# Kernel optimization log

Hardware: AMD Instinct MI355X
Metric: run time of the kernel (lower is better)

Reference implementation:

```python
"""One inference step (DEPTH layers) of a hybrid chunk-causal streaming encoder.

Per layer: h = RMSNorm(x); ONE combined input projection h @ w_in whose columns are split among
  * head group A (Conformer convolution module, 512 channels): GLU -> causal depthwise conv (width 31)
    -> LayerNorm over channels -> swish
  * head group B (differential attention, 4 heads, q/k head dim 64 per map, value dim 128):
    softmax(q1 k1^T + bias) - lambda * softmax(q2 k2^T + bias) over the block-causal chunk mask,
    T5 relative-position bias (32 buckets, table shared by all layers), per-head RMSNorm * (1 - lambda_init)
  outputs concatenated over groups -> ONE output projection -> residual add;
then h2 = RMSNorm(x); PEER product-key single-neuron expert retrieval (16384 experts, 8 heads, top-16)
-> residual add. A final RMSNorm closes the trunk.

Inputs:
  x_prompt   (BATCH, SEQ, D_MODEL)            first SEQ frames of BATCH new streams (positions 0..SEQ-1)
  x_sample   (DEC_BATCH, DEC_SEQ, D_MODEL)    next frames of DEC_BATCH running streams (positions PAST_LEN..)
  cache_k    (DEPTH, DEC_BATCH, PAST_LEN, N_HEADS, 2, HEAD_DIM)  cached k1/k2 rows
  cache_v    (DEPTH, DEC_BATCH, PAST_LEN, N_HEADS, V_DIM)        cached value rows
  state_conv (DEPTH, DEC_BATCH, CONV_WIDTH-1, C_CONV)            last GLU outputs feeding the depthwise conv
  + weights.
Returns the tuple
  (y_prompt  (BATCH, SEQ, D_MODEL),
   y_sample  (DEC_BATCH, DEC_SEQ, D_MODEL),
   k_prompt  (DEPTH, BATCH, SEQ, N_HEADS, 2, HEAD_DIM),
   v_prompt  (DEPTH, BATCH, SEQ, N_HEADS, V_DIM),
   conv_prompt (DEPTH, BATCH, CONV_WIDTH-1, C_CONV),
   k_sample  (DEPTH, DEC_BATCH, DEC_SEQ, N_HEADS, 2, HEAD_DIM),
   v_sample  (DEPTH, DEC_BATCH, DEC_SEQ, N_HEADS, V_DIM),
   conv_sample (DEPTH, DEC_BATCH, CONV_WIDTH-1, C_CONV)).
"""
import math
import jax, jax.numpy as jnp
from jax import lax

D_MODEL = 1024
BATCH = 16
SEQ = 2048
DEPTH = 1
DEC_BATCH = 8
DEC_SEQ = 64
PAST_LEN = 2048

CHUNK = 64
D_MIX = D_MODEL
C_CONV = D_MIX // 2
CONV_WIDTH = 31
N_HEADS = 4
HEAD_DIM = (D_MIX - C_CONV) // (2 * N_HEADS)
V_DIM = 2 * HEAD_DIM
QK_WIDTH = N_HEADS * 2 * HEAD_DIM
ATTN_WIDTH = N_HEADS * V_DIM
D_IN = 2 * C_CONV + 2 * QK_WIDTH + ATTN_WIDTH
N_BUCKETS = 32
MAX_DISTANCE = 128
Q_BLOCK = 128
N_KEYS = 128
N_EXPERTS = N_KEYS * N_KEYS
R_HEADS = 8
TOPK = 16
D_QUERY = 256
D_HALF = D_QUERY // 2
PEER_BLOCK = 128
EPS = 1e-6
NEG = -1e30


def _lambda_init(layer):
    return 0.8 - 0.6 * math.exp(-0.3 * layer)


def _rmsnorm(x, g):
    xf = x.astype(jnp.float32)
    y = xf * lax.rsqrt(jnp.mean(xf * xf, axis=-1, keepdims=True) + EPS)
    return (y * g.astype(jnp.float32)).astype(x.dtype)


def _rel_bucket(rel):
    nb = N_BUCKETS // 2
    max_exact = nb // 2
    ret = jnp.where(rel > 0, nb, 0)
    n = jnp.abs(rel)
    nf = jnp.maximum(n, 1).astype(jnp.float32)
    large = max_exact + (jnp.log(nf / max_exact) / math.log(MAX_DISTANCE / max_exact)
                         * (nb - max_exact)).astype(jnp.int32)
    large = jnp.minimum(large, nb - 1)
    return ret + jnp.where(n < max_exact, n, large)


def _project(x, g_mix, w_in):
    B, S, _ = x.shape
    z = _rmsnorm(x, g_mix) @ w_in
    glu_in, q, k, v = jnp.split(z, [2 * C_CONV, 2 * C_CONV + QK_WIDTH, 2 * C_CONV + 2 * QK_WIDTH], axis=-1)
    a = glu_in[..., :C_CONV] * jax.nn.sigmoid(glu_in[..., C_CONV:])
    q = q.reshape(B, S, N_HEADS, 2, HEAD_DIM)
    k = k.reshape(B, S, N_HEADS, 2, HEAD_DIM)
    v = v.reshape(B, S, N_HEADS, V_DIM)
    return a, q, k, v


def _conv_branch(a, left, conv_w, conv_b, ln_g, ln_b):
    padded = jnp.concatenate([left, a], axis=1)
    y = lax.conv_general_dilated(padded, conv_w[:, None, :], window_strides=(1,), padding='VALID',
                                 dimension_numbers=('NWC', 'WIO', 'NWC'), feature_group_count=C_CONV)
    yf = (y + conv_b).astype(jnp.float32)
    mu = jnp.mean(yf, axis=-1, keepdims=True)
    var = jnp.mean((yf - mu) ** 2, axis=-1, keepdims=True)
    yn = (yf - mu) * lax.rsqrt(var + EPS) * ln_g.astype(jnp.float32) + ln_b.astype(jnp.float32)
    return jax.nn.silu(yn).astype(a.dtype), padded[:, -(CONV_WIDTH - 1):]


def _diff_attn(q, k, v, q_pos, k_pos, rel_bias, lam):
    logits = jnp.einsum('bqhmd,bkhmd->bhmqk', q, k).astype(jnp.float32) * (HEAD_DIM ** -0.5)
    bias = jnp.moveaxis(rel_bias[_rel_bucket(k_pos[None, :] - q_pos[:, None])].astype(jnp.float32), -1, 0)
    logits = logits + bias[None, :, None]
    mask = (k_pos[None, :] // CHUNK) <= (q_pos[:, None] // CHUNK)
    p = jax.nn.softmax(jnp.where(mask, logits, NEG), axis=-1)
    attn = p[:, :, 0] - lam * p[:, :, 1]
    return jnp.einsum('bhqk,bkhe->bqhe', attn.astype(v.dtype), v)


def _subln(o, g, lambda_init):
    of = o.astype(jnp.float32)
    y = of * lax.rsqrt(jnp.mean(of * of, axis=-1, keepdims=True) + EPS) * g.astype(jnp.float32)
    y = y * (1.0 - lambda_init)
    B, S = o.shape[:2]
    return y.reshape(B, S, ATTN_WIDTH).astype(o.dtype)


def _peer(h, w_query, sub_keys, peer_u, peer_v):
    B, S, D = h.shape
    T = B * S
    n_blk = -(-T // PEER_BLOCK)
    flat = jnp.pad(h.reshape(T, D), ((0, n_blk * PEER_BLOCK - T), (0, 0))).reshape(n_blk, PEER_BLOCK, D)

    def one_block(xb):
        q = (xb @ w_query).reshape(PEER_BLOCK, R_HEADS, 2, D_HALF)
        s = jnp.einsum('trpd,rpnd->trpn', q, sub_keys).astype(jnp.float32)
        s_top, i_top = lax.top_k(s, TOPK)
        cand = s_top[:, :, 0, :, None] + s_top[:, :, 1, None, :]
        cand_idx = i_top[:, :, 0, :, None] * N_KEYS + i_top[:, :, 1, None, :]
        best, pos = lax.top_k(cand.reshape(PEER_BLOCK, R_HEADS, TOPK * TOPK), TOPK)
        idx = jnp.take_along_axis(cand_idx.reshape(PEER_BLOCK, R_HEADS, TOPK * TOPK), pos, axis=-1)
        gate = jax.nn.softmax(best, axis=-1)
        act = jax.nn.gelu(jnp.einsum('trkd,td->trk', peer_u[idx], xb).astype(jnp.float32), approximate=False)
        coef = (gate * act).astype(xb.dtype)
        return jnp.einsum('trk,trkd->td', coef, peer_v[idx])

    out = lax.map(one_block, flat)
    return out.reshape(n_blk * PEER_BLOCK, D)[:T].reshape(B, S, D)


def setup_inputs(seed: int = 0) -> dict:
    key = jax.random.key(seed)
    ks = jax.random.split(key, 24)
    nrm = lambda k, shape, s: jax.random.normal(k, shape, jnp.float32) * s
    return {
        "x_prompt": nrm(ks[0], (BATCH, SEQ, D_MODEL), 1.0),
        "x_sample": nrm(ks[1], (DEC_BATCH, DEC_SEQ, D_MODEL), 1.0),
        "cache_k": nrm(ks[2], (DEPTH, DEC_BATCH, PAST_LEN, N_HEADS, 2, HEAD_DIM), 1.0),
        "cache_v": nrm(ks[3], (DEPTH, DEC_BATCH, PAST_LEN, N_HEADS, V_DIM), 1.0),
        "state_conv": nrm(ks[4], (DEPTH, DEC_BATCH, CONV_WIDTH - 1, C_CONV), 0.5),
        "g_mix": 1.0 + nrm(ks[5], (DEPTH, D_MODEL), 0.02),
        "w_in": nrm(ks[6], (DEPTH, D_MODEL, D_IN), D_MODEL ** -0.5),
        "conv_w": nrm(ks[7], (DEPTH, CONV_WIDTH, C_CONV), CONV_WIDTH ** -0.5),
        "conv_b": nrm(ks[8], (DEPTH, C_CONV), 0.02),
        "conv_ln_g": 1.0 + nrm(ks[9], (DEPTH, C_CONV), 0.02),
        "conv_ln_b": nrm(ks[10], (DEPTH, C_CONV), 0.02),
        "lambda_q1": nrm(ks[11], (DEPTH, HEAD_DIM), 0.1),
        "lambda_k1": nrm(ks[12], (DEPTH, HEAD_DIM), 0.1),
        "lambda_q2": nrm(ks[13], (DEPTH, HEAD_DIM), 0.1),
        "lambda_k2": nrm(ks[14], (DEPTH, HEAD_DIM), 0.1),
        "subln_g": 1.0 + nrm(ks[15], (DEPTH, V_DIM), 0.02),
        "rel_bias": nrm(ks[16], (N_BUCKETS, N_HEADS), 0.5),
        "w_out": nrm(ks[17], (DEPTH, D_MIX, D_MODEL), D_MIX ** -0.5),
        "g_ffn": 1.0 + nrm(ks[18], (DEPTH, D_MODEL), 0.02),
        "w_query": nrm(ks[19], (DEPTH, D_MODEL, R_HEADS * D_QUERY), D_MODEL ** -0.5),
        "sub_keys": nrm(ks[20], (DEPTH, R_HEADS, 2, N_KEYS, D_HALF), D_HALF ** -0.5),
        "peer_u": nrm(ks[21], (DEPTH, N_EXPERTS, D_MODEL), D_MODEL ** -0.5),
        "peer_v": nrm(ks[22], (DEPTH, N_EXPERTS, D_MODEL), 0.25),
        "g_final": 1.0 + nrm(ks[23], (D_MODEL,), 0.02),
    }


def reference(x_prompt, x_sample, cache_k, cache_v, state_conv, g_mix, w_in, conv_w, conv_b,
              conv_ln_g, conv_ln_b, lambda_q1, lambda_k1, lambda_q2, lambda_k2, subln_g, rel_bias,
              w_out, g_ffn, w_query, sub_keys, peer_u, peer_v, g_final):
    B, S, _ = x_prompt.shape
    Bd, Sd, _ = x_sample.shape
    past = cache_k.shape[2]
    pos_p = jnp.arange(S, dtype=jnp.int32)
    pos_s = past + jnp.arange(Sd, dtype=jnp.int32)
    pos_all = jnp.arange(past + Sd, dtype=jnp.int32)

    xp, xs = x_prompt, x_sample
    kp_l, vp_l, cp_l, ks_l, vs_l, cs_l = [], [], [], [], [], []
    for l in range(DEPTH):
        lam_init = _lambda_init(l)
        lam = (jnp.exp(jnp.sum(lambda_q1[l].astype(jnp.float32) * lambda_k1[l].astype(jnp.float32)))
               - jnp.exp(jnp.sum(lambda_q2[l].astype(jnp.float32) * lambda_k2[l].astype(jnp.float32)))
               + lam_init)

        a_p, q_p, k_p, v_p = _project(xp, g_mix[l], w_in[l])
        zero_left = jnp.zeros((B, CONV_WIDTH - 1, C_CONV), a_p.dtype)
        conv_p, tail_p = _conv_branch(a_p, zero_left, conv_w[l], conv_b[l], conv_ln_g[l], conv_ln_b[l])
        outs = []
        for start in range(0, S, Q_BLOCK):
            stop = start + Q_BLOCK
            outs.append(_diff_attn(q_p[:, start:stop], k_p[:, :stop], v_p[:, :stop],
                                   pos_p[start:stop], pos_p[:stop], rel_bias, lam))
        att_p = _subln(jnp.concatenate(outs, axis=1), subln_g[l], lam_init)
        xp = xp + jnp.concatenate([conv_p, att_p], axis=-1) @ w_out[l]
        xp = xp + _peer(_rmsnorm(xp, g_ffn[l]), w_query[l], sub_keys[l], peer_u[l], peer_v[l])

        a_s, q_s, k_s, v_s = _project(xs, g_mix[l], w_in[l])
        conv_s, tail_s = _conv_branch(a_s, state_conv[l], conv_w[l], conv_b[l], conv_ln_g[l], conv_ln_b[l])
        keys = jnp.concatenate([cache_k[l], k_s], axis=1)
        vals = jnp.concatenate([cache_v[l], v_s], axis=1)
        att_s = _subln(_diff_attn(q_s, keys, vals, pos_s, pos_all, rel_bias, lam), subln_g[l], lam_init)
        xs = xs + jnp.concatenate([conv_s, att_s], axis=-1) @ w_out[l]
        xs = xs + _peer(_rmsnorm(xs, g_ffn[l]), w_query[l], sub_keys[l], peer_u[l], peer_v[l])

        kp_l.append(k_p); vp_l.append(v_p); cp_l.append(tail_p)
        ks_l.append(k_s); vs_l.append(v_s); cs_l.append(tail_s)

    y_prompt = _rmsnorm(xp, g_final)
    y_sample = _rmsnorm(xs, g_final)
    return (y_prompt, y_sample, jnp.stack(kp_l), jnp.stack(vp_l), jnp.stack(cp_l),
            jnp.stack(ks_l), jnp.stack(vs_l), jnp.stack(cs_l))
```

## Files before the change

kernel.hip:

```cpp
#include <hip/hip_runtime.h>
#include <hip/hip_cooperative_groups.h>
#include <cstdio>
#include <cstdint>
#include <cmath>
namespace cg = cooperative_groups;
#define CE_(a, b) do { const float t_ = fmaxf(a, b); b = fminf(a, b); a = t_; } while (0)
#define SORT16_DESC(V, O) do { CE_(V[(O)+0], V[(O)+1]); CE_(V[(O)+2], V[(O)+3]); CE_(V[(O)+0], V[(O)+2]); CE_(V[(O)+1], V[(O)+3]); CE_(V[(O)+1], V[(O)+2]); CE_(V[(O)+4], V[(O)+5]); CE_(V[(O)+6], V[(O)+7]); CE_(V[(O)+4], V[(O)+6]); CE_(V[(O)+5], V[(O)+7]); CE_(V[(O)+5], V[(O)+6]); CE_(V[(O)+0], V[(O)+4]); CE_(V[(O)+2], V[(O)+6]); CE_(V[(O)+2], V[(O)+4]); CE_(V[(O)+1], V[(O)+5]); CE_(V[(O)+3], V[(O)+7]); CE_(V[(O)+3], V[(O)+5]); CE_(V[(O)+1], V[(O)+2]); CE_(V[(O)+3], V[(O)+4]); CE_(V[(O)+5], V[(O)+6]); CE_(V[(O)+8], V[(O)+9]); CE_(V[(O)+10], V[(O)+11]); CE_(V[(O)+8], V[(O)+10]); CE_(V[(O)+9], V[(O)+11]); CE_(V[(O)+9], V[(O)+10]); CE_(V[(O)+12], V[(O)+13]); CE_(V[(O)+14], V[(O)+15]); CE_(V[(O)+12], V[(O)+14]); CE_(V[(O)+13], V[(O)+15]); CE_(V[(O)+13], V[(O)+14]); CE_(V[(O)+8], V[(O)+12]); CE_(V[(O)+10], V[(O)+14]); CE_(V[(O)+10], V[(O)+12]); CE_(V[(O)+9], V[(O)+13]); CE_(V[(O)+11], V[(O)+15]); CE_(V[(O)+11], V[(O)+13]); CE_(V[(O)+9], V[(O)+10]); CE_(V[(O)+11], V[(O)+12]); CE_(V[(O)+13], V[(O)+14]); CE_(V[(O)+0], V[(O)+8]); CE_(V[(O)+4], V[(O)+12]); CE_(V[(O)+4], V[(O)+8]); CE_(V[(O)+2], V[(O)+10]); CE_(V[(O)+6], V[(O)+14]); CE_(V[(O)+6], V[(O)+10]); CE_(V[(O)+2], V[(O)+4]); CE_(V[(O)+6], V[(O)+8]); CE_(V[(O)+10], V[(O)+12]); CE_(V[(O)+1], V[(O)+9]); CE_(V[(O)+5], V[(O)+13]); CE_(V[(O)+5], V[(O)+9]); CE_(V[(O)+3], V[(O)+11]); CE_(V[(O)+7], V[(O)+15]); CE_(V[(O)+7], V[(O)+11]); CE_(V[(O)+3], V[(O)+5]); CE_(V[(O)+7], V[(O)+9]); CE_(V[(O)+11], V[(O)+13]); CE_(V[(O)+1], V[(O)+2]); CE_(V[(O)+3], V[(O)+4]); CE_(V[(O)+5], V[(O)+6]); CE_(V[(O)+7], V[(O)+8]); CE_(V[(O)+9], V[(O)+10]); CE_(V[(O)+11], V[(O)+12]); CE_(V[(O)+13], V[(O)+14]); } while (0)
#define BITONIC16_DESC(V, O) do { CE_(V[(O)+0], V[(O)+8]); CE_(V[(O)+1], V[(O)+9]); CE_(V[(O)+2], V[(O)+10]); CE_(V[(O)+3], V[(O)+11]); CE_(V[(O)+4], V[(O)+12]); CE_(V[(O)+5], V[(O)+13]); CE_(V[(O)+6], V[(O)+14]); CE_(V[(O)+7], V[(O)+15]); CE_(V[(O)+0], V[(O)+4]); CE_(V[(O)+1], V[(O)+5]); CE_(V[(O)+2], V[(O)+6]); CE_(V[(O)+3], V[(O)+7]); CE_(V[(O)+8], V[(O)+12]); CE_(V[(O)+9], V[(O)+13]); CE_(V[(O)+10], V[(O)+14]); CE_(V[(O)+11], V[(O)+15]); CE_(V[(O)+0], V[(O)+2]); CE_(V[(O)+1], V[(O)+3]); CE_(V[(O)+4], V[(O)+6]); CE_(V[(O)+5], V[(O)+7]); CE_(V[(O)+8], V[(O)+10]); CE_(V[(O)+9], V[(O)+11]); CE_(V[(O)+12], V[(O)+14]); CE_(V[(O)+13], V[(O)+15]); CE_(V[(O)+0], V[(O)+1]); CE_(V[(O)+2], V[(O)+3]); CE_(V[(O)+4], V[(O)+5]); CE_(V[(O)+6], V[(O)+7]); CE_(V[(O)+8], V[(O)+9]); CE_(V[(O)+10], V[(O)+11]); CE_(V[(O)+12], V[(O)+13]); CE_(V[(O)+14], V[(O)+15]); } while (0)
namespace pg8 {
#define PG8_LAS __attribute__((address_space(3)))
typedef unsigned short bf16_t;
typedef short bf16x8 __attribute__((ext_vector_type(8)));
typedef float f32x4 __attribute__((ext_vector_type(4)));
typedef unsigned u32x4 __attribute__((ext_vector_type(4)));
constexpr int BM = 256, BK = 64, HALF = 128, HTB = HALF * BK * 2  , STAGE_BYTES = 8 * HTB, NXCD = 8, WGM = 8;

__host__ __device__ __forceinline__ int lds_byte(int r, int c) { const int st = (r >> 4) * 2 + (c >> 5), rr = r & 15, cc = c & 31, ob = rr * 64 + cc * 2; return st * 1024 + (ob ^ (((ob >> 9) & 1) << 5)); }
__host__ __device__ __forceinline__ void stage_rc(int b, int& R, int& C) { const int st = b / 1024, sb = b % 1024, swz = sb ^ (((sb >> 9) & 1) << 5); R = (st >> 1) * 16 + swz / 64; C = (st & 1) * 32 + (swz % 64) / 2; }
__host__ __device__ __forceinline__ int perm32(int rho) { const int n = rho >> 4, i = rho & 15; return 8 * (i >> 2) + 4 * n + (i & 3); }

struct Unit { int pm, pn; };
struct Gemm { const bf16_t* A; const bf16_t* Bt; int M, N, K; };

struct StaticOrder {
// ... 697 lines not shown
        u32x4 v = (u32x4){0u, 0u, 0u, 0u};
        if (sp >= 0) v = *(const u32x4*)(A + (size_t)(rbase + sp) * 512 + ch * 8);
        else if (!isp) { const float* sr = st + ((size_t)bd * 30 + (30 + sp)) * 512 + ch * 8; const f32x4 a0 = *(const f32x4*)sr, a1 = *(const f32x4*)(sr + 4);
            v.x = cvtpk(a0[0], a0[1]); v.y = cvtpk(a0[2], a0[3]); v.z = cvtpk(a1[0], a1[1]); v.w = cvtpk(a1[2], a1[3]); }
        *(LAS u32x4*)(lds + L_CA + rr * 1024 + ch * 16) = v;
    }
    __syncthreads();
    const int c0 = lane * 8;
    float bias8[8], g8[8], b8[8];
    { const f32x4 x0 = *(const f32x4*)(cb + c0), x1 = *(const f32x4*)(cb + c0 + 4), y0 = *(const f32x4*)(lg + c0), y1 = *(const f32x4*)(lg + c0 + 4), z0 = *(const f32x4*)(lb + c0), z1 = *(const f32x4*)(lb + c0 + 4);
#pragma unroll
      for (int q = 0; q < 4; ++q) { bias8[q] = x0[q]; bias8[4 + q] = x1[q]; g8[q] = y0[q]; g8[4 + q] = y1[q]; b8[q] = z0[q]; b8[4 + q] = z1[q]; } }
    for (int grp = 0; grp < 2; ++grp) {
        const int t0 = wid * 8 + grp * 4;
        float acc[4][8];
#pragma unroll
        for (int q = 0; q < 4; ++q)
#pragma unroll
            for (int c = 0; c < 8; ++c) acc[q][c] = bias8[c];
        const LAS unsigned char* ap = lds + L_CA + t0 * 1024 + lane * 16;
        const LAS unsigned char* wp = lds + L_CW + lane * 16;
#pragma unroll 1
        for (int j = 0; j < 31; ++j) {
            float w[8]; unpack8(*(const LAS u32x4*)(wp + j * 1024), w);
#pragma unroll
            for (int q = 0; q < 4; ++q) {
                float a[8]; unpack8(*(const LAS u32x4*)(ap + (j + q) * 1024), a);
#pragma unroll
                for (int c = 0; c < 8; ++c) acc[q][c] += w[c] * a[c];
            }
        }
#pragma unroll
        for (int q = 0; q < 4; ++q) {
            float sm = 0.f;
#pragma unroll
            for (int c = 0; c < 8; ++c) sm += acc[q][c];
            const float mu = wave_total(sm) * (1.f / 512.f);
            float sv = 0.f;
#pragma unroll
            for (int c = 0; c < 8; ++c) { acc[q][c] -= mu; sv += acc[q][c] * acc[q][c]; }
            const float rstd = 1.f / sqrtf(wave_total(sv) * (1.f / 512.f) + EPS);
            float y[8];
#pragma unroll
            for (int c = 0; c < 8; ++c) { y[c] = acc[q][c] * rstd * g8[c] + b8[c]; y[c] = y[c] / (1.f + __expf(-y[c])); }
            u32x4 w; w.x = cvtpk(y[0], y[1]); w.y = cvtpk(y[2], y[3]); w.z = cvtpk(y[4], y[5]); w.w = cvtpk(y[6], y[7]);
            *(u32x4*)(MIX + (size_t)(row0 + t0 + q) * 1024 + c0) = w;
        }
    }
}

constexpr int N_SAMPLE_UNITS = 32, N_PROMPT_UNITS = 1024, N_CONV_UNITS = NT / 64, N_UNITS = N_SAMPLE_UNITS + N_PROMPT_UNITS + N_CONV_UNITS;

__device__ __forceinline__ void phase2(const Params& p, LAS unsigned char* lds, int tid, int lane, int wid, int cidx, int mode) {
    LAS float* bt = (LAS float*)(lds + L_BIAS);
    for (int e = tid; e < 4 * 320; e += 512) { const int hh = e / 320, rel = (e % 320) - 256; bt[e] = (p.in[16][rel_bucket(rel) * 4 + hh] - p.in[16][15 * 4 + hh]) * LOG2E; }
    for (int c = tid; c < 31 * 64; c += 512) {
        const float* wr = p.in[7] + (size_t)c * 8; const f32x4 a0 = *(const f32x4*)wr, a1 = *(const f32x4*)(wr + 4);
        u32x4 v; v.x = cvtpk(a0[0], a0[1]); v.y = cvtpk(a0[2], a0[3]); v.z = cvtpk(a1[0], a1[1]); v.w = cvtpk(a1[2], a1[3]);
        *(LAS u32x4*)(lds + L_CW + c * 16) = v;
    }
    const float d1 = wave_sum(p.in[11][lane] * p.in[12][lane]), d2 = wave_sum(p.in[13][lane] * p.in[14][lane]);
    const float lam = expf(d1) - expf(d2) + 0.2f;
    unsigned* ctr = (unsigned*)(p.ws + WS_CTL) + 64 * cidx;
    volatile LAS unsigned* sw = (volatile LAS unsigned*)(lds + MISC_OFF);
    __syncthreads();
    for (;;) {
        __syncthreads();
        if (tid == 0) sw[0] = atomicAdd(ctr, 1u);
        __syncthreads();
        const int u = (int)sw[0];
        if (u >= N_UNITS) break;
        if (mode == 1 && u >= N_SAMPLE_UNITS + N_PROMPT_UNITS) continue;
        if (mode == 2 && u < N_SAMPLE_UNITS + N_PROMPT_UNITS) continue;
        int tid_ = tid; asm volatile("" : "+v"(tid_));
        if (u < N_SAMPLE_UNITS + N_PROMPT_UNITS) {
            const int v = u - N_SAMPLE_UNITS; const int bh = v & 63; const bool smp = u < N_SAMPLE_UNITS;
            attn_unit(p, lds, smp ? 1 : 0, smp ? (u >> 2) : (bh >> 2), smp ? (u & 3) : (bh & 3), smp ? 0 : 15 - (v >> 6), lam, tid_, tid_ & 63, wid);
        } else conv_unit(p, lds, u - N_SAMPLE_UNITS - N_PROMPT_UNITS, tid_, tid_ & 63, wid);
    }
}
}

template <class F> __device__ __forceinline__ void mini_gemm(const bf16_t* A, const bf16_t* Bt, int N, int lane, int wave, F epi) {
    const int ntasks = 16 * (N / 64), G = gridDim.x;
    const int fr = lane & 15, fq = lane >> 4;
    for (int task = wave * G + (int)blockIdx.x; task < ntasks; task += 8 * G) {
        const int rb = task & 15, cb = task >> 4;
        pg8::f32x4 acc[2][4];
#pragma unroll
        for (int m = 0; m < 2; ++m)
#pragma unroll
            for (int n = 0; n < 4; ++n) acc[m][n] = (pg8::f32x4){0.f, 0.f, 0.f, 0.f};
        const bf16_t* ap = A + (size_t)(rb * 32 + fr) * 1024 + 8 * fq;
        const bf16_t* bp = Bt + (size_t)(cb * 64 + fr) * 1024 + 8 * fq;
#pragma unroll 4
        for (int k0 = 0; k0 < 1024; k0 += 32) {
            const bf16x8 a0 = *(const bf16x8*)(ap + k0), a1 = *(const bf16x8*)(ap + 16 * 1024 + k0);
            bf16x8 b[4];
#pragma unroll
            for (int n = 0; n < 4; ++n) b[n] = *(const bf16x8*)(bp + (size_t)n * 16 * 1024 + k0);
#pragma unroll
            for (int n = 0; n < 4; ++n) { acc[0][n] = __builtin_amdgcn_mfma_f32_16x16x32_bf16(b[n], a0, acc[0][n], 0, 0, 0); acc[1][n] = __builtin_amdgcn_mfma_f32_16x16x32_bf16(b[n], a1, acc[1][n], 0, 0, 0); }
        }
#pragma unroll
        for (int m = 0; m < 2; ++m) epi(rb * 32 + 16 * m + fr, cb, fq, acc[m]);
    }
}

__device__ __forceinline__ void phase3b(const Params& p, int lane, int wave) {
    const int gw = blockIdx.x * 8 + wave, NGW = gridDim.x * 8;
    bf16_t* H2 = (bf16_t*)(p.ws + WS_H2);
    for (int m = gw; m < NT; m += 2 * NGW) { const int m2 = m + NGW < NT ? m + NGW : m; rms_row2_bf16(p.out + (size_t)m * DM, p.out + (size_t)m2 * DM, p.in[18], H2 + (size_t)m * DM, H2 + (size_t)m2 * DM, lane); }
}

constexpr int P4B_KPITCH = 272, P4B_K_BYTES = 128 * P4B_KPITCH, P4B_Q_BYTES = 32 * P4B_KPITCH;
static_assert(P4B_K_BYTES + 8 * P4B_Q_BYTES <= RING_BYTES, "P4b LDS map");
__device__ __forceinline__ void phase4b(const Params& p, LAS unsigned char* lds, int tid, int lane, int wave) {
    const bf16_t* QP = (const bf16_t*)(p.ws + WS_QP); const bf16_t* SK = (const bf16_t*)(p.ws + WS_SK);
    float* TK = (float*)(p.ws + WS_TK);
    const int r32 = lane & 31, hi = lane >> 5;
    const int G = gridDim.x;
    for (int rp = blockIdx.x & 15; rp < 16; rp += (G < 16 ? G : 16)) {
        const int nbr = (G - rp + 15) >> 4, member = (int)blockIdx.x >> 4;
        __syncthreads();
        for (int c = tid; c < 128 * 16; c += 512) { const int row = c >> 4, ch = c & 15; *(LAS u32x4*)(lds + row * P4B_KPITCH + ch * 16) = *(const u32x4*)(SK + ((size_t)rp * 128 + row) * 128 + ch * 8); }
        __syncthreads();
        LAS unsigned char* qs = lds + P4B_K_BYTES + wave * P4B_Q_BYTES;
        for (int tg = member * 8 + wave; tg < NT / 32; tg += nbr * 8) {
            const int t0 = tg * 32;
#pragma unroll
            for (int i = 0; i < 8; ++i) { const int row = 4 * i + (lane >> 4), ch = lane & 15; *(LAS u32x4*)(qs + row * P4B_KPITCH + ch * 16) = *(const u32x4*)(QP + (size_t)(t0 + row) * 2048 + rp * 128 + ch * 8); }
            bf16x8 qf[8];
#pragma unroll
            for (int s = 0; s < 8; ++s) qf[s] = *(const LAS bf16x8*)(qs + r32 * P4B_KPITCH + (2 * s + hi) * 16);
            float v[64];
#pragma unroll
            for (int mt = 0; mt < 4; ++mt) {
                f32x16 S;
#pragma unroll
                for (int r = 0; r < 16; ++r) S[r] = 0.f;
                const LAS unsigned char* kp = lds + (32 * mt + r32) * P4B_KPITCH + hi * 16;
#pragma unroll
                for (int s = 0; s < 8; ++s) S = att::mfma32(*(const LAS bf16x8*)(kp + s * 32), qf[s], S);
#pragma unroll
                for (int r = 0; r < 16; ++r) { const int n = 32 * mt + (r & 3) + 8 * (r >> 2) + 4 * hi; v[mt * 16 + r] = __uint_as_float((__float_as_uint(S[r]) & ~127u) | (unsigned)(127 - n)); }
            }
            SORT16_DESC(v, 0); SORT16_DESC(v, 16); SORT16_DESC(v, 32); SORT16_DESC(v, 48);
#pragma unroll
            for (int i = 0; i < 16; ++i) { v[i] = fmaxf(v[i], v[31 - i]); v[32 + i] = fmaxf(v[32 + i], v[63 - i]); }
            BITONIC16_DESC(v, 0); BITONIC16_DESC(v, 32);
#pragma unroll
            for (int i = 0; i < 16; ++i) v[i] = fmaxf(v[i], v[47 - i]);
            BITONIC16_DESC(v, 0);
            float w[16];
#pragma unroll
            for (int i = 0; i < 16; ++i) w[i] = fmaxf(v[i], __shfl_xor(v[15 - i], 32));
            BITONIC16_DESC(w, 0);
            if (hi == 0) {
                f32x4* dst = (f32x4*)(TK + ((size_t)(t0 + r32) * 16 + rp) * 16);
#pragma unroll
                for (int q = 0; q < 4; ++q) dst[q] = (f32x4){w[4 * q], w[4 * q + 1], w[4 * q + 2], w[4 * q + 3]};
            }
        }
    }
}

__device__ __forceinline__ void phase5a(const Params& p, int tid) {
    const float* TK = (const float*)(p.ws + WS_TK);
    int* IDX = (int*)(p.ws + WS_IDX); float* GATE = (float*)(p.ws + WS_GATE);
    const float NEG_INF = -__builtin_huge_valf();
    for (int item = blockIdx.x * 512 + tid; item < NT * 8; item += gridDim.x * 512) {
        const int tok = item >> 3, r = item & 7;
        const f32x4* pa = (const f32x4*)(TK + ((size_t)tok * 16 + 2 * r) * 16);
        float a[16], b[16]; int ia[16], ib[16];
#pragma unroll
        for (int q = 0; q < 4; ++q) { const f32x4 x = pa[q], y = pa[4 + q];
#pragma unroll
            for (int j = 0; j < 4; ++j) { a[4 * q + j] = x[j]; b[4 * q + j] = y[j]; } }
#pragma unroll
        for (int i = 0; i < 16; ++i) { const unsigned ua = __float_as_uint(a[i]), ub = __float_as_uint(b[i]); ia[i] = 127 - (int)(ua & 127u); ib[i] = 127 - (int)(ub & 127u); a[i] = __uint_as_float(ua & ~127u); b[i] = __uint_as_float(ub & ~127u); }
        float cv[50]; int cid[50];
        {
            int c = 0;
#pragma unroll
            for (int i = 0; i < 16; ++i)
#pragma unroll
                for (int j = 0; j < 16; ++j)
                    if ((i + 1) * (j + 1) <= 16) { const float s = a[i] + b[j]; cv[c] = __uint_as_float((__float_as_uint(s) & ~63u) | (unsigned)(63 - c)); cid[c] = ia[i] * 128 + ib[j]; ++c; }
        }
        float best[16]; int bid[16];
#pragma unroll
        for (int it = 0; it < 16; ++it) {
            float mx = cv[0];
#pragma unroll
            for (int c = 1; c < 50; ++c) mx = fmaxf(mx, cv[c]);
            int id = 0;
#pragma unroll
            for (int c = 0; c < 50; ++c) { const bool hit = cv[c] == mx; id = hit ? cid[c] : id; cv[c] = hit ? NEG_INF : cv[c]; }
            best[it] = __uint_as_float(__float_as_uint(mx) & ~63u); bid[it] = id;
        }
        float ssum = 0.f;
        { const f32x4* sp = (const f32x4*)((const float*)(p.ws + WS_SSQ) + (size_t)tok * 16);
#pragma unroll
          for (int q = 0; q < 4; ++q) { const f32x4 v4 = sp[q]; ssum += (v4[0] + v4[1]) + (v4[2] + v4[3]); } }
        const float rstd = 1.f / sqrtf(ssum * (1.f / DM) + EPS);
        if (r == 0) ((float*)(p.ws + WS_RSTD))[tok] = rstd;
        float e[16], sum = 0.f;
#pragma unroll
        for (int k = 0; k < 16; ++k) { e[k] = __expf((best[k] - best[0]) * rstd); sum += e[k]; }
        const float rinv = 1.f / sum;
        int* io = IDX + (size_t)tok * 128 + r * 16; float* go = GATE + (size_t)tok * 128 + r * 16;
#pragma unroll
        for (int k = 0; k < 16; ++k) { io[k] = bid[k]; go[k] = e[k] * rinv; }
    }
}

__device__ __forceinline__ float gelu_erf(float x) { return 0.5f * x * (1.f + erff(x * 0.70710678118654752f)); }
__device__ __forceinline__ void fp8x16_to_f32(const u32x4 q, float (&f)[16]) {
    const f32x2 c0 = __builtin_amdgcn_cvt_pk_f32_fp8(q.x, false), c1 = __builtin_amdgcn_cvt_pk_f32_fp8(q.x, true), c2 = __builtin_amdgcn_cvt_pk_f32_fp8(q.y, false), c3 = __builtin_amdgcn_cvt_pk_f32_fp8(q.y, true);
    const f32x2 c4 = __builtin_amdgcn_cvt_pk_f32_fp8(q.z, false), c5 = __builtin_amdgcn_cvt_pk_f32_fp8(q.z, true), c6 = __builtin_amdgcn_cvt_pk_f32_fp8(q.w, false), c7 = __builtin_amdgcn_cvt_pk_f32_fp8(q.w, true);
    f[0] = c0.x; f[1] = c0.y; f[2] = c1.x; f[3] = c1.y; f[4] = c2.x; f[5] = c2.y; f[6] = c3.x; f[7] = c3.y;
    f[8] = c4.x; f[9] = c4.y; f[10] = c5.x; f[11] = c5.y; f[12] = c6.x; f[13] = c6.y; f[14] = c7.x; f[15] = c7.y;
}
__device__ __forceinline__ void slice_group(int& x, int& gwx, int& nwx, int wave) {
    x = blockIdx.x & 7; const int nbx = ((int)gridDim.x - x + 7) >> 3; gwx = ((int)blockIdx.x >> 3) * 8 + wave; nwx = nbx * 8;
}
__device__ __forceinline__ void phase5u(const Params& p, LAS unsigned char* lds, int lane, int wave) {
    int x, gwx, nwx; slice_group(x, gwx, nwx, wave);
    const unsigned char* PU8 = p.ws + WS_PU8 + (size_t)x * 16384 * 128;
    const bf16_t* H2 = (const bf16_t*)(p.ws + WS_XG) + 128 * x;
    const int* IDX = (const int*)(p.ws + WS_IDX); float* PACT = (float*)(p.ws + WS_PACT) + (size_t)x * NT * 128;
    LAS int* l_idx = (LAS int*)(lds + wave * 512);
    const int g = lane >> 3, sub = lane & 7;
    const unsigned char* rowp = PU8 + sub * 16;
    int r_idxA = 0, r_idxB = 0;
    u32x4 hA0, hA1, hB0, hB1; hA0 = hA1 = hB0 = hB1 = (u32x4){0u, 0u, 0u, 0u};
    u32x4 qA[16], qB[16];
#define P5U_LOADIDX(T) do { if ((T) < NT) { r_idxA = IDX[(size_t)(T) * 128 + lane]; r_idxB = IDX[(size_t)(T) * 128 + 64 + lane]; } } while (0)
#define P5U_ISSUE(Q, H0, H1, T) do { if ((T) < NT) { l_idx[lane] = r_idxA; l_idx[64 + lane] = r_idxB; \
        H0 = *(const u32x4*)(H2 + (size_t)(T) * DM + 16 * sub); H1 = *(const u32x4*)(H2 + (size_t)(T) * DM + 16 * sub + 8); \
        _Pragma("unroll") for (int q_ = 0; q_ < 4; ++q_) { const u32x4 iv = *(const LAS u32x4*)(l_idx + 16 * g + 4 * q_); \
            Q[4 * q_] = *(const u32x4*)(rowp + (size_t)iv.x * 128); Q[4 * q_ + 1] = *(const u32x4*)(rowp + (size_t)iv.y * 128); \
            Q[4 * q_ + 2] = *(const u32x4*)(rowp + (size_t)iv.z * 128); Q[4 * q_ + 3] = *(const u32x4*)(rowp + (size_t)iv.w * 128); } } } while (0)
#define P5U_COMPUTE(Q, H0, H1, T) do { \
        f32x2 hf[8]; \
        hf[0] = (f32x2){bflo(H0.x), bfhi(H0.x)}; hf[1] = (f32x2){bflo(H0.y), bfhi(H0.y)}; hf[2] = (f32x2){bflo(H0.z), bfhi(H0.z)}; hf[3] = (f32x2){bflo(H0.w), bfhi(H0.w)}; \
        hf[4] = (f32x2){bflo(H1.x), bfhi(H1.x)}; hf[5] = (f32x2){bflo(H1.y), bfhi(H1.y)}; hf[6] = (f32x2){bflo(H1.z), bfhi(H1.z)}; hf[7] = (f32x2){bflo(H1.w), bfhi(H1.w)}; \
        float resA = 0.f, resB = 0.f; \
        _Pragma("unroll") for (int i = 0; i < 16; ++i) { \
            f32x2 s2 = __builtin_amdgcn_cvt_pk_f32_fp8(Q[i].x, false) * hf[0]; \
            s2 = __builtin_elementwise_fma(__builtin_amdgcn_cvt_pk_f32_fp8(Q[i].x, true), hf[1], s2); \
            s2 = __builtin_elementwise_fma(__builtin_amdgcn_cvt_pk_f32_fp8(Q[i].y, false), hf[2], s2); \
            s2 = __builtin_elementwise_fma(__builtin_amdgcn_cvt_pk_f32_fp8(Q[i].y, true), hf[3], s2); \
            s2 = __builtin_elementwise_fma(__builtin_amdgcn_cvt_pk_f32_fp8(Q[i].z, false), hf[4], s2); \
            s2 = __builtin_elementwise_fma(__builtin_amdgcn_cvt_pk_f32_fp8(Q[i].z, true), hf[5], s2); \
            s2 = __builtin_elementwise_fma(__builtin_amdgcn_cvt_pk_f32_fp8(Q[i].w, false), hf[6], s2); \
            s2 = __builtin_elementwise_fma(__builtin_amdgcn_cvt_pk_f32_fp8(Q[i].w, true), hf[7], s2); \
            float sr = s2.x + s2.y; \
            DPP_ADD(sr, 0xB1); DPP_ADD(sr, 0x4E); DPP_ADD(sr, 0x141); \
            if (i < 8) resA = (sub == i) ? sr : resA; else resB = (sub == i - 8) ? sr : resB; } \
        PACT[(size_t)(T) * 128 + 16 * g + sub] = resA; PACT[(size_t)(T) * 128 + 16 * g + 8 + sub] = resB; } while (0)
    int tok = gwx;
    P5U_LOADIDX(tok);
    P5U_ISSUE(qA, hA0, hA1, tok);
    P5U_LOADIDX(tok + nwx);
    for (; tok < NT; tok += 2 * nwx) {
        P5U_ISSUE(qB, hB0, hB1, tok + nwx);
        P5U_LOADIDX(tok + 2 * nwx);
        P5U_COMPUTE(qA, hA0, hA1, tok);
        if (tok + nwx >= NT) break;
        P5U_ISSUE(qA, hA0, hA1, tok + 2 * nwx);
        P5U_LOADIDX(tok + 3 * nwx);
        P5U_COMPUTE(qB, hB0, hB1, tok + nwx);
    }
#undef P5U_LOADIDX
#undef P5U_ISSUE
#undef P5U_COMPUTE
}
__device__ __forceinline__ void phase5c(const Params& p, int tid) {
    const float* PACT = (const float*)(p.ws + WS_PACT); const float* SCU = (const float*)(p.ws + WS_SCU); const float* SCV = (const float*)(p.ws + WS_SCV);
    const int* IDX = (const int*)(p.ws + WS_IDX); const float* GATE = (const float*)(p.ws + WS_GATE); float* COEF = (float*)(p.ws + WS_COEF); const float* RSTD = (const float*)(p.ws + WS_RSTD);
    const size_t n = (size_t)NT * 128, n4 = n / 4, stride = (size_t)gridDim.x * 512;
    for (size_t i0 = (size_t)blockIdx.x * 512 + tid; i0 < n4; i0 += 2 * stride) {
        f32x4 a[2], g[2]; u32x4 e[2]; f32x4 pa[2][8]; float rs[2];
#pragma unroll
        for (int u = 0; u < 2; ++u) {
            const size_t it = (i0 + u * stride < n4 ? i0 + u * stride : i0) * 4;
#pragma unroll
            for (int xx = 0; xx < 8; ++xx) pa[u][xx] = *(const f32x4*)(PACT + (size_t)xx * n + it);
            e[u] = *(const u32x4*)(IDX + it); g[u] = *(const f32x4*)(GATE + it); rs[u] = RSTD[it >> 7];
        }
        float su[2][4], sv[2][4];
// ... 4 lines not shown
#pragma unroll
        for (int u = 0; u < 2; ++u) {
            a[u] = ((pa[u][0] + pa[u][1]) + (pa[u][2] + pa[u][3])) + ((pa[u][4] + pa[u][5]) + (pa[u][6] + pa[u][7]));
            f32x4 c;
#pragma unroll
            for (int j = 0; j < 4; ++j) c[j] = g[u][j] * gelu_erf(a[u][j] * (rs[u] * su[u][j])) * sv[u][j];
            if (i0 + u * stride < n4) *(f32x4*)(COEF + (i0 + u * stride) * 4) = c;
        }
    }
}

constexpr int P5V_LDS_PER_WAVE = 1024 + 8 * 136 * 4;
__device__ __forceinline__ void phase5v(const Params& p, LAS unsigned char* lds, int lane, int wave) {
    int x, gwx, nwx; slice_group(x, gwx, nwx, wave);
    const unsigned char* PV8 = p.ws + WS_PV8 + (size_t)x * 16384 * 128;
    const int* IDX = (const int*)(p.ws + WS_IDX); const float* COEF = (const float*)(p.ws + WS_COEF);
    LAS int* l_idx = (LAS int*)(lds + wave * P5V_LDS_PER_WAVE); LAS float* l_cf = (LAS float*)(l_idx + 128); LAS float* red = l_cf + 128;
    const int g = lane >> 3, sub = lane & 7;
    const unsigned char* rowp = PV8 + sub * 16;
    const int c1 = 16 * (lane & 7) + (lane >> 3);
    int r_idxA = 0, r_idxB = 0; float r_cA = 0.f, r_cB = 0.f;
    u32x4 qA[16], qB[16]; f32x4 cfA[4], cfB[4]; float xA0 = 0.f, xA1 = 0.f, xB0 = 0.f, xB1 = 0.f;
#define P5V_LOADIDX(T) do { if ((T) < NT) { r_idxA = IDX[(size_t)(T) * 128 + lane]; r_idxB = IDX[(size_t)(T) * 128 + 64 + lane]; r_cA = COEF[(size_t)(T) * 128 + lane]; r_cB = COEF[(size_t)(T) * 128 + 64 + lane]; } } while (0)
#define P5V_ISSUE(Q, CF, X0, X1, T) do { if ((T) < NT) { l_idx[lane] = r_idxA; l_idx[64 + lane] = r_idxB; l_cf[lane] = r_cA; l_cf[64 + lane] = r_cB; \
        { const float* xr_ = p.out + (size_t)(T) * DM + 128 * x; X0 = xr_[c1]; X1 = xr_[c1 + 8]; } \
        _Pragma("unroll") for (int q_ = 0; q_ < 4; ++q_) { const u32x4 iv = *(const LAS u32x4*)(l_idx + 16 * g + 4 * q_); CF[q_] = *(const LAS f32x4*)(l_cf + 16 * g + 4 * q_); \
            Q[4 * q_] = *(const u32x4*)(rowp + (size_t)iv.x * 128); Q[4 * q_ + 1] = *(const u32x4*)(rowp + (size_t)iv.y * 128); \
            Q[4 * q_ + 2] = *(const u32x4*)(rowp + (size_t)iv.z * 128); Q[4 * q_ + 3] = *(const u32x4*)(rowp + (size_t)iv.w * 128); } } } while (0)
#define P5V_COMPUTE(Q, CF, X0, X1, T) do { \
        f32x2 acc[8]; \
        _Pragma("unroll") for (int j = 0; j < 8; ++j) acc[j] = (f32x2){0.f, 0.f}; \
        _Pragma("unroll") for (int i = 0; i < 16; ++i) { \
            const float cs_ = CF[i >> 2][i & 3]; const f32x2 c2 = (f32x2){cs_, cs_}; \
            acc[0] = __builtin_elementwise_fma(__builtin_amdgcn_cvt_pk_f32_fp8(Q[i].x, false), c2, acc[0]); \
            acc[1] = __builtin_elementwise_fma(__builtin_amdgcn_cvt_pk_f32_fp8(Q[i].x, true), c2, acc[1]); \
            acc[2] = __builtin_elementwise_fma(__builtin_amdgcn_cvt_pk_f32_fp8(Q[i].y, false), c2, acc[2]); \
            acc[3] = __builtin_elementwise_fma(__builtin_amdgcn_cvt_pk_f32_fp8(Q[i].y, true), c2, acc[3]); \
            acc[4] = __builtin_elementwise_fma(__builtin_amdgcn_cvt_pk_f32_fp8(Q[i].z, false), c2, acc[4]); \
            acc[5] = __builtin_elementwise_fma(__builtin_amdgcn_cvt_pk_f32_fp8(Q[i].z, true), c2, acc[5]); \
            acc[6] = __builtin_elementwise_fma(__builtin_amdgcn_cvt_pk_f32_fp8(Q[i].w, false), c2, acc[6]); \
            acc[7] = __builtin_elementwise_fma(__builtin_amdgcn_cvt_pk_f32_fp8(Q[i].w, true), c2, acc[7]); } \
        _Pragma("unroll") for (int j = 0; j < 8; ++j) { red[g * 136 + (2 * j) * 8 + sub] = acc[j].x; red[g * 136 + (2 * j + 1) * 8 + sub] = acc[j].y; } \
        float s1 = X0, s2_ = X1; \
        _Pragma("unroll") for (int gg = 0; gg < 8; ++gg) { s1 += red[gg * 136 + lane]; s2_ += red[gg * 136 + 64 + lane]; } \
        { float* xr_ = p.out + (size_t)(T) * DM + 128 * x; xr_[c1] = s1; xr_[c1 + 8] = s2_; } } while (0)
    int tok = gwx;
    P5V_LOADIDX(tok);
    P5V_ISSUE(qA, cfA, xA0, xA1, tok);
    P5V_LOADIDX(tok + nwx);
    for (; tok < NT; tok += 2 * nwx) {
        P5V_ISSUE(qB, cfB, xB0, xB1, tok + nwx);
        P5V_LOADIDX(tok + 2 * nwx);
        P5V_COMPUTE(qA, cfA, xA0, xA1, tok);
        if (tok + nwx >= NT) break;
        P5V_ISSUE(qA, cfA, xA0, xA1, tok + 2 * nwx);
        P5V_LOADIDX(tok + 3 * nwx);
        P5V_COMPUTE(qB, cfB, xB0, xB1, tok + nwx);
    }
#undef P5V_LOADIDX
#undef P5V_ISSUE
#undef P5V_COMPUTE
}

__device__ __forceinline__ void phase6(const Params& p, int lane, int wave) {
    const int gw = blockIdx.x * 8 + wave, NGW = gridDim.x * 8;
    const f32x4* gr = (const f32x4*)p.in[23] + lane;
    for (int m = gw; m < NT; m += 2 * NGW) {
        const bool two = m + NGW < NT;
        f32x4* xa = (f32x4*)(p.out + (size_t)m * DM) + lane; f32x4* xb = (f32x4*)(p.out + (size_t)(two ? m + NGW : m) * DM) + lane;
        f32x4 va[4], vb[4]; float sa = 0.f, sb = 0.f;
#pragma unroll
        for (int j = 0; j < 4; ++j) { va[j] = xa[64 * j]; vb[j] = xb[64 * j]; }
#pragma unroll
        for (int j = 0; j < 4; ++j) { sa += (va[j][0] * va[j][0] + va[j][1] * va[j][1]) + (va[j][2] * va[j][2] + va[j][3] * va[j][3]); sb += (vb[j][0] * vb[j][0] + vb[j][1] * vb[j][1]) + (vb[j][2] * vb[j][2] + vb[j][3] * vb[j][3]); }
        const float ra_ = 1.f / sqrtf(wave_total(sa) * (1.f / DM) + EPS), rb_ = 1.f / sqrtf(wave_total(sb) * (1.f / DM) + EPS);
#pragma unroll
        for (int j = 0; j < 4; ++j) { const f32x4 gg = gr[64 * j]; xa[64 * j] = va[j] * ra_ * gg; if (two) xb[64 * j] = vb[j] * rb_ * gg; }
    }
}

__global__ void __launch_bounds__(512, 2) fwd_megakernel(Params p) {
    extern __shared__ __attribute__((aligned(16))) unsigned char lds_raw[];
    LAS unsigned char* lds = (LAS unsigned char*)lds_raw;
    cg::grid_group grid = cg::this_grid();
    const int tid0 = threadIdx.x, wave = __builtin_amdgcn_readfirstlane(tid0 >> 6);
#define PHASE_IDS() int tid = tid0; asm volatile("" : "+v"(tid)); const int lane = tid & 63; (void)lane
    const int G = gridDim.x;
    volatile LAS unsigned* MISC = (volatile LAS unsigned*)(lds + MISC_OFF);
    if (tid0 < 32) MISC[tid0] = 0u;
    __syncthreads();
    XcdBarrier bar = xcd_barrier_post((unsigned*)(p.ws + WS_CTL) + 4096, MISC + 8);
#define GSYNC() xcd_barrier(bar)

#ifndef RPT_MASK
#define RPT_MASK 0
#endif
#if RPT_MASK
#define RPT(bit) for (int rpt_ = 0; rpt_ < (((RPT_MASK) >> (bit)) & 1) + 1; ++rpt_)
#else
#define RPT(bit) if (constexpr int rpt_ = 0; true)
#endif
    RPT(0) { PHASE_IDS(); phase0(p, lds, tid, lane, wave); grid.sync(); }
    RPT(1) {
        PHASE_IDS();
        pg8::Gemm g{(const bf16_t*)(p.ws + WS_H), (const bf16_t*)(p.ws + WS_WINT), NT, DIN, 1024};
        pg8::StaticOrder S; S.init(NT, DIN, G, (int)blockIdx.x);
        pg8::EpiProj E{(bf16_t*)(p.ws + WS_A), (bf16_t*)(p.ws + WS_Q), (bf16_t*)(p.ws + WS_KP), (bf16_t*)(p.ws + WS_VP), (bf16_t*)(p.ws + WS_KS), (bf16_t*)(p.ws + WS_VS), p.out};
        pg8::gemm_phase<pg8::EpiProj, pg8::StaticOrder, true, true>(lds, g, S, E);
        {
            const int nwg = (NT / 256) * (DIN / 256), rem = nwg % G, c = (int)blockIdx.x;
            if (rem == 0) prep_late(p, lds, tid, lane, wave, c, G);
            else if (c >= rem) prep_late(p, lds, tid, lane, wave, c - rem, G - rem);
        }
        GSYNC();
    }
    #ifndef P2MODE
#define P2MODE 0
#endif
    RPT(2) { PHASE_IDS(); att::phase2(p, lds, tid, lane, wave, rpt_, (((RPT_MASK) >> 2) & 1) && rpt_ == 0 ? P2MODE : 0); GSYNC(); }
    RPT(3) {
        PHASE_IDS();
        pg8::Gemm g{(const bf16_t*)(p.ws + WS_MIX), (const bf16_t*)(p.ws + WS_WOUTT), NP, 1024, 1024};
        pg8::StaticOrder S; S.init(NP, 1024, G, (int)blockIdx.x);
        pg8::EpiRes E{p.in[0], p.in[1], p.out, (bf16_t*)(p.ws + WS_XG), p.in[18], (float*)(p.ws + WS_SSQ)};
        pg8::gemm_phase<pg8::EpiRes, pg8::StaticOrder, true, true>(lds, g, S, E);
        {
            const float* xs = p.in[1]; float* xo = p.out + (size_t)NP * DM; bf16_t* go = (bf16_t*)(p.ws + WS_XG) + (size_t)NP * DM; const float* gff = p.in[18]; float* sso = (float*)(p.ws + WS_SSQ) + (size_t)NP * 16;
            mini_gemm((const bf16_t*)(p.ws + WS_MIX) + (size_t)NP * DM, (const bf16_t*)(p.ws + WS_WOUTT), 1024, lane, wave,
                      [=](int row, int cb, int fq, const pg8::f32x4 (&a)[4]) {
                          float sq = 0.f;
#pragma unroll
                          for (int n = 0; n < 4; ++n) {
                              const int col = cb * 64 + 16 * n + 4 * fq;
                              const pg8::f32x4 v = *(const pg8::f32x4*)(xs + (size_t)row * DM + col) + a[n];
                              *(pg8::f32x4*)(xo + (size_t)row * DM + col) = v;
                              *(u32x2*)(go + (size_t)row * DM + col) = pg8::pack4(v * *(const pg8::f32x4*)(gff + col));
                              sq += (v[0] * v[0] + v[1] * v[1]) + (v[2] * v[2] + v[3] * v[3]);
                          }
                          sq += __shfl_xor(sq, 16); sq += __shfl_xor(sq, 32);
                          if (fq == 0) sso[(size_t)row * 16 + cb] = sq;
                      });
        }
        GSYNC();
    }
    RPT(5) {
        PHASE_IDS();
        pg8::Gemm g{(const bf16_t*)(p.ws + WS_XG), (const bf16_t*)(p.ws + WS_WQT), NP, 2048, 1024};
        pg8::StaticOrder S; S.init(NP, 2048, G, (int)blockIdx.x);
        pg8::EpiBf16<0> E{(bf16_t*)(p.ws + WS_QP), 2048, nullptr, 0, 0, 1.f};
        pg8::gemm_phase<pg8::EpiBf16<0>, pg8::StaticOrder, true, true>(lds, g, S, E);
        {
            bf16_t* qo = (bf16_t*)(p.ws + WS_QP) + (size_t)NP * 2048;
            mini_gemm((const bf16_t*)(p.ws + WS_XG) + (size_t)NP * DM, (const bf16_t*)(p.ws + WS_WQT), 2048, lane, wave,
                      [=](int row, int cb, int fq, const pg8::f32x4 (&a)[4]) {
#pragma unroll
                          for (int n = 0; n < 4; ++n) *(u32x2*)(qo + (size_t)row * 2048 + cb * 64 + 16 * n + 4 * fq) = pg8::pack4(a[n]);
                      });
        }
        GSYNC();
    }
    RPT(6) { PHASE_IDS(); phase4b(p, lds, tid, lane, wave); GSYNC(); }
    RPT(7) { PHASE_IDS(); phase5a(p, tid); GSYNC(); }
    RPT(8) { PHASE_IDS(); phase5u(p, lds, lane, wave); GSYNC(); }
    RPT(9) { PHASE_IDS(); phase5c(p, tid); GSYNC(); }
    { PHASE_IDS(); phase5v(p, lds, lane, wave); }
    GSYNC();
    { PHASE_IDS(); phase6(p, lane, wave); }
}

extern "C" void kernel_launch(void* const* d_in, const int* in_sizes, int n_in, void* d_out, int out_size, void* d_ws, size_t ws_size, hipStream_t stream) {
    static int grid = 0;
    if (grid == 0) {
        if (n_in != 24 || out_size != (int)OUT_TOTAL || ws_size < WS_END) { fprintf(stderr, "kernel_launch: unexpected shapes: n_in %d out %d ws %zu (need %zu)\n", n_in, out_size, ws_size, (size_t)WS_END); grid = -1; return; }
        int dev = 0, cus = 0, per_cu = 0;
        (void)hipGetDevice(&dev);
        (void)hipDeviceGetAttribute(&cus, hipDeviceAttributeMultiprocessorCount, dev);
        if (hipFuncSetAttribute((const void*)fwd_megakernel, hipFuncAttributeMaxDynamicSharedMemorySize, LDS_BYTES) != hipSuccess) { fprintf(stderr, "kernel_launch: hipFuncSetAttribute failed\n"); grid = -1; return; }
        if (hipOccupancyMaxActiveBlocksPerMultiprocessor(&per_cu, (const void*)fwd_megakernel, 512, LDS_BYTES) != hipSuccess || per_cu < 1) { fprintf(stderr, "kernel_launch: occupancy query gave %d\n", per_cu); per_cu = 1; }
        (void)hipGetLastError();
        grid = cus * 1;
        if (per_cu < 1) grid = -1;
    }
    if (grid < 0) return;
    (void)hipMemsetAsync((char*)d_ws + WS_CTL, 0, CTL_BYTES, stream);
    Params p{};
    for (int i = 0; i < 24; ++i) p.in[i] = (const float*)d_in[i];
    p.out = (float*)d_out; p.ws = (unsigned char*)d_ws;
    void* args[] = {&p};
    hipError_t e = hipLaunchCooperativeKernel((const void*)fwd_megakernel, dim3(grid), dim3(512), args, LDS_BYTES, stream);
    if (e != hipSuccess) fprintf(stderr, "cooperative launch failed: %s (grid %d)\n", hipGetErrorString(e), grid);
}
```

Before: 1.735 ms.

## Use sorting network for PEER top-k, shrink mini-GEMM tiles, swap grid sync

```diff
diff --git a/kernel.hip b/kernel.hip
--- a/kernel.hip
+++ b/kernel.hip
@@ -803,28 +803,25 @@
 }
 
 template <class F> __device__ __forceinline__ void mini_gemm(const bf16_t* A, const bf16_t* Bt, int N, int lane, int wave, F epi) {
-    const int ntasks = 16 * (N / 64), G = gridDim.x;
+    const int ntasks = 32 * (N / 64), G = gridDim.x;
     const int fr = lane & 15, fq = lane >> 4;
     for (int task = wave * G + (int)blockIdx.x; task < ntasks; task += 8 * G) {
-        const int rb = task & 15, cb = task >> 4;
-        pg8::f32x4 acc[2][4];
-#pragma unroll
-        for (int m = 0; m < 2; ++m)
-#pragma unroll
-            for (int n = 0; n < 4; ++n) acc[m][n] = (pg8::f32x4){0.f, 0.f, 0.f, 0.f};
-        const bf16_t* ap = A + (size_t)(rb * 32 + fr) * 1024 + 8 * fq;
+        const int rb = task & 31, cb = task >> 5;
+        pg8::f32x4 acc[4];
+#pragma unroll
+        for (int n = 0; n < 4; ++n) acc[n] = (pg8::f32x4){0.f, 0.f, 0.f, 0.f};
+        const bf16_t* ap = A + (size_t)(rb * 16 + fr) * 1024 + 8 * fq;
         const bf16_t* bp = Bt + (size_t)(cb * 64 + fr) * 1024 + 8 * fq;
-#pragma unroll 4
+#pragma unroll 8
         for (int k0 = 0; k0 < 1024; k0 += 32) {
-            const bf16x8 a0 = *(const bf16x8*)(ap + k0), a1 = *(const bf16x8*)(ap + 16 * 1024 + k0);
+            const bf16x8 a0 = *(const bf16x8*)(ap + k0);
             bf16x8 b[4];
 #pragma unroll
             for (int n = 0; n < 4; ++n) b[n] = *(const bf16x8*)(bp + (size_t)n * 16 * 1024 + k0);
 #pragma unroll
-            for (int n = 0; n < 4; ++n) { acc[0][n] = __builtin_amdgcn_mfma_f32_16x16x32_bf16(b[n], a0, acc[0][n], 0, 0, 0); acc[1][n] = __builtin_amdgcn_mfma_f32_16x16x32_bf16(b[n], a1, acc[1][n], 0, 0, 0); }
-        }
-#pragma unroll
-        for (int m = 0; m < 2; ++m) epi(rb * 32 + 16 * m + fr, cb, fq, acc[m]);
+            for (int n = 0; n < 4; ++n) acc[n] = __builtin_amdgcn_mfma_f32_16x16x32_bf16(b[n], a0, acc[n], 0, 0, 0);
+        }
+        epi(rb * 16 + fr, cb, fq, acc);
     }
 }
 
@@ -886,49 +883,61 @@
     }
 }
 
-__device__ __forceinline__ void phase5a(const Params& p, int tid) {
+__device__ __forceinline__ void phase5a(const Params& p, LAS unsigned char* lds, int tid) {
     const float* TK = (const float*)(p.ws + WS_TK);
     int* IDX = (int*)(p.ws + WS_IDX); float* GATE = (float*)(p.ws + WS_GATE);
     const float NEG_INF = -__builtin_huge_valf();
+    LAS unsigned* rec = (LAS unsigned*)(lds + tid * 36);
     for (int item = blockIdx.x * 512 + tid; item < NT * 8; item += gridDim.x * 512) {
         const int tok = item >> 3, r = item & 7;
         const f32x4* pa = (const f32x4*)(TK + ((size_t)tok * 16 + 2 * r) * 16);
-        float a[16], b[16]; int ia[16], ib[16];
+        float a[16], b[16];
 #pragma unroll
         for (int q = 0; q < 4; ++q) { const f32x4 x = pa[q], y = pa[4 + q];
 #pragma unroll
             for (int j = 0; j < 4; ++j) { a[4 * q + j] = x[j]; b[4 * q + j] = y[j]; } }
-#pragma unroll
-        for (int i = 0; i < 16; ++i) { const unsigned ua = __float_as_uint(a[i]), ub = __float_as_uint(b[i]); ia[i] = 127 - (int)(ua & 127u); ib[i] = 127 - (int)(ub & 127u); a[i] = __uint_as_float(ua & ~127u); b[i] = __uint_as_float(ub & ~127u); }
-        float cv[50]; int cid[50];
+        float ssum = 0.f;
+        { const f32x4* sp = (const f32x4*)((const float*)(p.ws + WS_SSQ) + (size_t)tok * 16);
+#pragma unroll
+          for (int q = 0; q < 4; ++q) { const f32x4 v4 = sp[q]; ssum += (v4[0] + v4[1]) + (v4[2] + v4[3]); } }
+#pragma unroll
+        for (int q = 0; q < 4; ++q) {
+            unsigned wa = 0u, wb = 0u;
+#pragma unroll
+            for (int j = 0; j < 4; ++j) { const unsigned ua = __float_as_uint(a[4 * q + j]), ub = __float_as_uint(b[4 * q + j]);
+                wa |= (127u - (ua & 127u)) << (8 * j); wb |= (127u - (ub & 127u)) << (8 * j);
+                a[4 * q + j] = __uint_as_float(ua & ~127u); b[4 * q + j] = __uint_as_float(ub & ~127u); }
+            rec[q] = wa; rec[4 + q] = wb;
+        }
+        float v[64];
         {
             int c = 0;
 #pragma unroll
             for (int i = 0; i < 16; ++i)
 #pragma unroll
                 for (int j = 0; j < 16; ++j)
-                    if ((i + 1) * (j + 1) <= 16) { const float s = a[i] + b[j]; cv[c] = __uint_as_float((__float_as_uint(s) & ~63u) | (unsigned)(63 - c)); cid[c] = ia[i] * 128 + ib[j]; ++c; }
-        }
-        float best[16]; int bid[16];
-#pragma unroll
-        for (int it = 0; it < 16; ++it) {
-            float mx = cv[0];
-#pragma unroll
-            for (int c = 1; c < 50; ++c) mx = fmaxf(mx, cv[c]);
-            int id = 0;
-#pragma unroll
-            for (int c = 0; c < 50; ++c) { const bool hit = cv[c] == mx; id = hit ? cid[c] : id; cv[c] = hit ? NEG_INF : cv[c]; }
-            best[it] = __uint_as_float(__float_as_uint(mx) & ~63u); bid[it] = id;
-        }
-        float ssum = 0.f;
-        { const f32x4* sp = (const f32x4*)((const float*)(p.ws + WS_SSQ) + (size_t)tok * 16);
-#pragma unroll
-          for (int q = 0; q < 4; ++q) { const f32x4 v4 = sp[q]; ssum += (v4[0] + v4[1]) + (v4[2] + v4[3]); } }
+                    if ((i + 1) * (j + 1) <= 16) { v[c] = __uint_as_float((__float_as_uint(a[i] + b[j]) & ~255u) | (unsigned)(255 - (16 * i + j))); ++c; }
+#pragma unroll
+            for (int c2 = 50; c2 < 64; ++c2) v[c2] = NEG_INF;
+        }
+        SORT16_DESC(v, 0); SORT16_DESC(v, 16); SORT16_DESC(v, 32); SORT16_DESC(v, 48);
+#pragma unroll
+        for (int i = 0; i < 16; ++i) { v[i] = fmaxf(v[i], v[31 - i]); v[32 + i] = fmaxf(v[32 + i], v[63 - i]); }
+        BITONIC16_DESC(v, 0); BITONIC16_DESC(v, 32);
+#pragma unroll
+        for (int i = 0; i < 16; ++i) v[i] = fmaxf(v[i], v[47 - i]);
+        BITONIC16_DESC(v, 0);
         const float rstd = 1.f / sqrtf(ssum * (1.f / DM) + EPS);
         if (r == 0) ((float*)(p.ws + WS_RSTD))[tok] = rstd;
-        float e[16], sum = 0.f;
-#pragma unroll
-        for (int k = 0; k < 16; ++k) { e[k] = __expf((best[k] - best[0]) * rstd); sum += e[k]; }
+        const LAS unsigned char* rb = (const LAS unsigned char*)rec;
+        float e[16], sum = 0.f; int bid[16];
+        const float best0 = __uint_as_float(__float_as_uint(v[0]) & ~255u);
+#pragma unroll
+        for (int k = 0; k < 16; ++k) {
+            const unsigned u = __float_as_uint(v[k]); const unsigned code = 255u - (u & 255u);
+            bid[k] = (int)rb[code >> 4] * 128 + (int)rb[16 + (code & 15u)];
+            e[k] = __expf((__uint_as_float(u & ~255u) - best0) * rstd); sum += e[k];
+        }
         const float rinv = 1.f / sum;
         int* io = IDX + (size_t)tok * 128 + r * 16; float* go = GATE + (size_t)tok * 128 + r * 16;
 #pragma unroll
@@ -1099,7 +1108,6 @@
 __global__ void __launch_bounds__(512, 2) fwd_megakernel(Params p) {
     extern __shared__ __attribute__((aligned(16))) unsigned char lds_raw[];
     LAS unsigned char* lds = (LAS unsigned char*)lds_raw;
-    cg::grid_group grid = cg::this_grid();
     const int tid0 = threadIdx.x, wave = __builtin_amdgcn_readfirstlane(tid0 >> 6);
 #define PHASE_IDS() int tid = tid0; asm volatile("" : "+v"(tid)); const int lane = tid & 63; (void)lane
     const int G = gridDim.x;
@@ -1117,7 +1125,7 @@
 #else
 #define RPT(bit) if (constexpr int rpt_ = 0; true)
 #endif
-    RPT(0) { PHASE_IDS(); phase0(p, lds, tid, lane, wave); grid.sync(); }
+    RPT(0) { PHASE_IDS(); phase0(p, lds, tid, lane, wave); GSYNC(); }
     RPT(1) {
         PHASE_IDS();
         pg8::Gemm g{(const bf16_t*)(p.ws + WS_H), (const bf16_t*)(p.ws + WS_WINT), NT, DIN, 1024};
@@ -1177,7 +1185,7 @@
         GSYNC();
     }
     RPT(6) { PHASE_IDS(); phase4b(p, lds, tid, lane, wave); GSYNC(); }
-    RPT(7) { PHASE_IDS(); phase5a(p, tid); GSYNC(); }
+    RPT(7) { PHASE_IDS(); phase5a(p, lds, tid); GSYNC(); }
     RPT(8) { PHASE_IDS(); phase5u(p, lds, lane, wave); GSYNC(); }
     RPT(9) { PHASE_IDS(); phase5c(p, tid); GSYNC(); }
     { PHASE_IDS(); phase5v(p, lds, lane, wave); }
```

After: 1.674 ms. 3.5% less time.
